# Kernel tuning notes

Hardware: AMD Instinct MI355X
Metric: run time of the kernel (lower is better)

## Reference

```python
import jax, jax.numpy as jnp
from jax import lax
import numpy as np

D_MODEL = 1024
BATCH = 8
SEQ = 4096
DEPTH = 2

CHUNK = 64
RET_HEADS = 4
RET_HEAD_DIM = 128
RET_WIDTH = RET_HEADS * RET_HEAD_DIM
RWKV_HEADS = 8
RWKV_HEAD_DIM = 64
RWKV_WIDTH = RWKV_HEADS * RWKV_HEAD_DIM
DECAY_LORA = 64
AAA_LORA = 64
MV_LORA = 32
GATE_LORA = 160
D_FF = 2816
CONV_WIDTH = 3
ROPE_BASE = 10000.0
LN_EPS = 1e-5
RET_NORM_EPS = 1e-6
LNX_EPS = 64e-5
DEEPNORM_ALPHA = (2 * DEPTH) ** 0.25
DEEPNORM_BETA = (8 * DEPTH) ** -0.25
RWKV_SHIFT_WIDTH = 3 * RWKV_WIDTH + DECAY_LORA + AAA_LORA + GATE_LORA
IN_WIDTH = 4 * RET_WIDTH + RWKV_SHIFT_WIDTH + 2 * D_MODEL


def _split(t, sizes):
    out, o = [], 0
    for s in sizes:
        out.append(t[..., o:o + s])
        o += s
    return out


def _layer_norm(x, g, b):
    xf = x.astype(jnp.float32)
    xc = xf - jnp.mean(xf, -1, keepdims=True)
    var = jnp.mean(xc * xc, -1, keepdims=True)
    return xc * lax.rsqrt(var + LN_EPS) * g.astype(jnp.float32) + b.astype(jnp.float32)


def _token_shift(z, mu):
    z_prev = jnp.pad(z[:, :-1], ((0, 0), (1, 0), (0, 0)))
    return z + mu * (z_prev - z)


def _rotary(t, pos):
    half = t.shape[-1] // 2
    inv_freq = ROPE_BASE ** (-jnp.arange(half, dtype=jnp.float32) / half)
    ang = pos[:, None] * inv_freq[None, :]
    cos = jnp.cos(ang)[None, :, None, :]
    sin = jnp.sin(ang)[None, :, None, :]
    t1, t2 = t[..., :half], t[..., half:]
    return jnp.concatenate([t1 * cos - t2 * sin, t1 * sin + t2 * cos], -1)


def _retention_core(q, k, v):
    B, S, H, Dh = q.shape
    N = S // CHUNK
    log_g = jnp.log(1.0 - 2.0 ** (-5.0 - jnp.arange(H, dtype=jnp.float32)))
    idx = jnp.arange(CHUNK, dtype=jnp.float32)
    intra_decay = jnp.exp(log_g[:, None, None] * jnp.abs(idx[:, None] - idx[None, :]))
    q_decay = jnp.exp(log_g[None, :] * (idx[:, None] + 1.0))
    k_decay = jnp.exp(log_g[None, :] * (CHUNK - 1.0 - idx[:, None]))
    chunk_decay = jnp.exp(log_g * CHUNK)
    qc = q.reshape(B, N, CHUNK, H, Dh)
    kc = k.reshape(B, N, CHUNK, H, Dh)
    vc = v.reshape(B, N, CHUNK, H, Dh)
    scores = jnp.einsum('bnchd,bnshd->bnhcs', qc, kc) * intra_decay
    intra = jnp.einsum('bnhcs,bnshd->bnchd', scores, vc)

    def step(R, inp):
        qi, ki, vi = inp
        cross = jnp.einsum('bchd,bhde->bche', qi, R) * q_decay[None, :, :, None]
        R = R * chunk_decay[None, :, None, None] + jnp.einsum(
            'bchd,bche->bhde', ki * k_decay[None, :, :, None], vi)
        return R, cross

    R0 = jnp.zeros((B, H, Dh, Dh), jnp.float32)
    xs = (jnp.moveaxis(qc, 1, 0), jnp.moveaxis(kc, 1, 0), jnp.moveaxis(vc, 1, 0))
    _, cross = lax.scan(step, R0, xs)
    cross = jnp.moveaxis(cross, 0, 1)
    return (intra + cross).reshape(B, S, H, Dh)


def _retention_branch(q, k, v, g, pos, w_o):
    B, S, _ = q.shape
    shp = (B, S, RET_HEADS, RET_HEAD_DIM)
    qh = _rotary(q.astype(jnp.float32).reshape(shp), pos)
    kh = _rotary(k.astype(jnp.float32).reshape(shp), pos) * RET_HEAD_DIM ** -0.5
    vh = v.astype(jnp.float32).reshape(shp)
    o = _retention_core(qh, kh, vh)
    o = o * lax.rsqrt(jnp.mean(o * o, -1, keepdims=True) + RET_NORM_EPS)
    o = o.reshape(B, S, RET_WIDTH) * jax.nn.silu(g.astype(jnp.float32))
    return o.astype(q.dtype) @ w_o


def _rwkv7_recurrence(r, w, k, v, a, b):
    B, S, H, N = r.shape

    def step(state, inp):
        r_t, w_t, k_t, v_t, a_t, b_t = inp
        sa = jnp.einsum('bhij,bhj->bhi', state, a_t)
        state = (state * w_t[:, :, None, :] + sa[..., None] * b_t[:, :, None, :]
                 + v_t[..., None] * k_t[:, :, None, :])
        y = jnp.einsum('bhij,bhj->bhi', state, r_t)
        return state, y

    xs = tuple(jnp.moveaxis(t, 1, 0) for t in (r, w, k, v, a, b))
    _, y = lax.scan(step, jnp.zeros((B, H, N, N), jnp.float32), xs)
    return jnp.moveaxis(y, 0, 1)


def _rwkv7_branch(z, v_first, vres, w0, w2, a0, a2, g2, k_k, k_a, r_k, lnx_g, lnx_b, w_o):
    B, S, _ = z.shape
    f32 = jnp.float32
    r, k, v, wl, al, gl = _split(z, [RWKV_WIDTH] * 3 + [DECAY_LORA, AAA_LORA, GATE_LORA])
    w_log = -jax.nn.softplus(-(w0 + jnp.tanh(wl) @ w2)) - 0.5
    decay = jnp.exp(-jnp.exp(w_log.astype(f32)))
    a = jax.nn.sigmoid(a0 + al @ a2)
    if vres is None:
        v_first = v
    else:
        vl, v0, v2 = vres
        v = v + (v_first - v) * jax.nn.sigmoid(v0 + vl @ v2)
    g = jax.nn.sigmoid(gl) @ g2

    def heads(t):
        return t.astype(f32).reshape(B, S, RWKV_HEADS, RWKV_HEAD_DIM)

    kk = heads(k * k_k)
    kk = kk / jnp.maximum(jnp.sqrt(jnp.sum(kk * kk, -1, keepdims=True)), 1e-12)
    k = k * (1.0 + (a - 1.0) * k_a)
    rh, kh, vh, ah = heads(r), heads(k), heads(v), heads(a)
    y = _rwkv7_recurrence(rh, heads(decay), kh, vh, -kk, kk * ah)
    yc = y - jnp.mean(y, -1, keepdims=True)
    yn = yc * lax.rsqrt(jnp.mean(yc * yc, -1, keepdims=True) + LNX_EPS)
    yn = yn.reshape(B, S, RWKV_WIDTH) * lnx_g + lnx_b
    bonus = jnp.sum(rh * kh * r_k, -1, keepdims=True) * vh
    y = yn + bonus.reshape(B, S, RWKV_WIDTH)
    return (y * g).astype(z.dtype) @ w_o, v_first


def _causal_dwconv(z, w, b):
    S = z.shape[1]
    zp = jnp.pad(z, ((0, 0), (CONV_WIDTH - 1, 0), (0, 0)))
    out = zp[:, 0:S] * w[0]
    for j in range(1, CONV_WIDTH):
        out = out + zp[:, j:j + S] * w[j]
    return out + b


def setup_inputs(seed: int = 0) -> dict:
    key = jax.random.key(seed)
    ks = iter(jax.random.split(key, 40))
    f32 = jnp.float32
    L, D = DEPTH, D_MODEL
    beta = DEEPNORM_BETA

    def nrm(shape, scale):
        return jax.random.normal(next(ks), shape, f32) * scale

    x = nrm((BATCH, SEQ, D), 1.0)
    col_scale = np.ones((IN_WIDTH,), np.float32)
    col_scale[2 * RET_WIDTH:3 * RET_WIDTH] = beta
    rv = 4 * RET_WIDTH + 2 * RWKV_WIDTH
    col_scale[rv:rv + RWKV_WIDTH] = beta
    w_in = nrm((L, D, IN_WIDTH), D ** -0.5) * jnp.asarray(col_scale)
    mu_shift = jax.random.uniform(next(ks), (L, RWKV_SHIFT_WIDTH), f32)
    w_vres_in = nrm((L - 1, D, MV_LORA), D ** -0.5)
    mu_vres = jax.random.uniform(next(ks), (L - 1, MV_LORA), f32)
    v0 = 1.0 + nrm((L - 1, RWKV_WIDTH), 0.1)
    v2 = nrm((L - 1, MV_LORA, RWKV_WIDTH), MV_LORA ** -0.5)
    w0 = jax.random.uniform(next(ks), (L, RWKV_WIDTH), f32, -3.0, 0.0)
    w2 = nrm((L, DECAY_LORA, RWKV_WIDTH), 0.5 * DECAY_LORA ** -0.5)
    a0 = nrm((L, RWKV_WIDTH), 0.1)
    a2 = nrm((L, AAA_LORA, RWKV_WIDTH), AAA_LORA ** -0.5)
    g2 = nrm((L, GATE_LORA, RWKV_WIDTH), GATE_LORA ** -0.5)
    k_k = 0.85 + nrm((L, RWKV_WIDTH), 0.05)
    k_a = 1.0 + nrm((L, RWKV_WIDTH), 0.05)
    r_k = nrm((L, RWKV_HEADS, RWKV_HEAD_DIM), 0.1)
    lnx_g = 1.0 + nrm((L, RWKV_WIDTH), 0.05)
    lnx_b = nrm((L, RWKV_WIDTH), 0.02)
    w_ret_o = nrm((L, RET_WIDTH, D), RET_WIDTH ** -0.5 * beta)
    w_rwkv_o = nrm((L, RWKV_WIDTH, D), RWKV_WIDTH ** -0.5 * beta)
    w_out = nrm((L, D, D), D ** -0.5 * beta)
    ln1_g = 1.0 + nrm((L, D), 0.05)
    ln1_b = nrm((L, D), 0.02)
    w_up = nrm((L, D, 2 * D_FF), D ** -0.5)
    conv_w = nrm((L, CONV_WIDTH, D_FF), CONV_WIDTH ** -0.5)
    conv_b = nrm((L, D_FF), 0.02)
    w_down = nrm((L, D_FF, D), D_FF ** -0.5 * beta)
    ln2_g = 1.0 + nrm((L, D), 0.05)
    ln2_b = nrm((L, D), 0.02)
    return {'x': x, 'w_in': w_in, 'mu_shift': mu_shift, 'w_vres_in': w_vres_in,
            'mu_vres': mu_vres, 'v0': v0, 'v2': v2, 'w0': w0, 'w2': w2, 'a0': a0,
            'a2': a2, 'g2': g2, 'k_k': k_k, 'k_a': k_a, 'r_k': r_k, 'lnx_g': lnx_g,
            'lnx_b': lnx_b, 'w_ret_o': w_ret_o, 'w_rwkv_o': w_rwkv_o, 'w_out': w_out,
            'ln1_g': ln1_g, 'ln1_b': ln1_b, 'w_up': w_up, 'conv_w': conv_w,
            'conv_b': conv_b, 'w_down': w_down, 'ln2_g': ln2_g, 'ln2_b': ln2_b}


def reference(x, w_in, mu_shift, w_vres_in, mu_vres, v0, v2, w0, w2, a0, a2, g2, k_k, k_a,
              r_k, lnx_g, lnx_b, w_ret_o, w_rwkv_o, w_out, ln1_g, ln1_b, w_up, conv_w,
              conv_b, w_down, ln2_g, ln2_b):
    dtype = x.dtype
    S = x.shape[1]
    pos = jnp.arange(S, dtype=jnp.float32)
    v_first = None
    for l in range(DEPTH):
        if l == 0:
            h = x @ w_in[0]
            vres_in = None
        else:
            h = x @ jnp.concatenate([w_in[l], w_vres_in[l - 1]], axis=1)
        q, k, v, g_ret, rw, gate_a, gate_b = _split(
            h, [RET_WIDTH] * 4 + [RWKV_SHIFT_WIDTH, D_MODEL, D_MODEL])
        if l > 0:
            vl = _token_shift(h[..., IN_WIDTH:], mu_vres[l - 1])
            vres_in = (vl, v0[l - 1], v2[l - 1])
        ret_out = _retention_branch(q, k, v, g_ret, pos, w_ret_o[l])
        rwkv_out, v_first = _rwkv7_branch(
            _token_shift(rw, mu_shift[l]), v_first, vres_in, w0[l], w2[l], a0[l], a2[l],
            g2[l], k_k[l], k_a[l], r_k[l], lnx_g[l], lnx_b[l], w_rwkv_o[l])
        mixed = jax.nn.sigmoid(gate_a) * ret_out + jax.nn.sigmoid(gate_b) * rwkv_out
        x = _layer_norm(DEEPNORM_ALPHA * x + mixed @ w_out[l], ln1_g[l], ln1_b[l]).astype(dtype)
        up = x @ w_up[l]
        gate = _causal_dwconv(up[..., :D_FF], conv_w[l], conv_b[l])
        ffn = (jax.nn.silu(gate) * up[..., D_FF:]) @ w_down[l]
        x = _layer_norm(DEEPNORM_ALPHA * x + ffn, ln2_g[l], ln2_b[l]).astype(dtype)
    return x
```

## Files before the change

### kernel.hip

```cpp
#include <hip/hip_runtime.h>
#include <hip/hip_cooperative_groups.h>
#include <cstdio>
#include <cstdint>
namespace cg = cooperative_groups;
namespace pg8 {
#define PG8_LAS __attribute__((address_space(3)))
typedef unsigned short bf16_t;
typedef short bf16x8 __attribute__((ext_vector_type(8)));
typedef float f32x4 __attribute__((ext_vector_type(4)));
typedef unsigned u32x4 __attribute__((ext_vector_type(4)));
constexpr int BM = 256, BK = 64, HALF = 128, HTB = HALF * BK * 2  , STAGE_BYTES = 8 * HTB, NXCD = 8, WGM = 8;

__host__ __device__ __forceinline__ int lds_byte(int r, int c) { const int st = (r >> 4) * 2 + (c >> 5), rr = r & 15, cc = c & 31, ob = rr * 64 + cc * 2; return st * 1024 + (ob ^ (((ob >> 9) & 1) << 5)); }
__host__ __device__ __forceinline__ void stage_rc(int b, int& R, int& C) { const int st = b / 1024, sb = b % 1024, swz = sb ^ (((sb >> 9) & 1) << 5); R = (st >> 1) * 16 + swz / 64; C = (st & 1) * 32 + (swz % 64) / 2; }
__host__ __device__ __forceinline__ int perm32(int rho) { const int n = rho >> 4, i = rho & 15; return 8 * (i >> 2) + 4 * n + (i & 3); }

struct Unit { int pm, pn; };
struct Gemm { const bf16_t* A; const bf16_t* Bt; int M, N, K, lda; };

struct StaticOrder {
    int nM, nN, nwg, G, c;
    __host__ __device__ void init(int M, int N, int G_, int c_) { nM = M / BM; nN = N / BM; nwg = nM * nN; G = G_; c = c_; }
    __host__ __device__ bool next(int i, Unit& u) const {
        const long L = (long)i * G + c; if (L >= nwg) return false;
// ... 271 lines not shown
}
__device__ __forceinline__ bool tr_seg(int& it, const float* W, int K, int N, bf16_t* WT, int drow_base, LAS float* scr, int lane) {
    const int nblk = N / 32, items = (K / 64) * nblk;
    if (it < items) { const int kb = it / nblk, nb = it % nblk; tr_block(W, N, kb * 64, nb * 32, WT, K, drow_base + nb * 32, scr, lane); return true; }
    it -= items; return false;
}
__device__ __forceinline__ const float* gin(LAS unsigned char* lds, int i);
__device__ __forceinline__ void weights_phase(LAS unsigned char* lds, int l) {
    unsigned char* wsb = (unsigned char*)gin(lds, 29);
    const int tid = otid(), lane = tid & 63, wave = tid >> 6;
    LAS float* scr = (LAS float*)(lds + wave * 8704);
    bf16_t* WB = (bf16_t*)(wsb + OFF_W);
    const int gw = obid() * 8 + wave, NGW = gridDim.x * 8;
    constexpr int NITEMS = 2960 + 16 + 256 + 256 + 512 + 2816 + 1408;
    for (int it0 = gw; it0 < NITEMS; it0 += NGW) { int it = it0;
        if (tr_seg(it, gin(lds, 1) + (size_t)l * 1024 * 5920, 1024, 5920, WB + W_WIN, 0, scr, lane)) continue;
        if (it < 16) { if (l == 1) tr_block(gin(lds, 3), 32, it * 64, 0, WB + W_WIN, 1024, 5920, scr, lane); continue; } it -= 16;
        if (tr_seg(it, gin(lds, 17) + (size_t)l * 512 * 1024, 512, 1024, WB + W_RETO, 0, scr, lane)) continue;
        if (tr_seg(it, gin(lds, 18) + (size_t)l * 512 * 1024, 512, 1024, WB + W_RWKVO, 0, scr, lane)) continue;
        if (tr_seg(it, gin(lds, 19) + (size_t)l * 1024 * 1024, 1024, 1024, WB + W_WOUT, 0, scr, lane)) continue;
        if (tr_seg(it, gin(lds, 22) + (size_t)l * 1024 * 5632, 1024, 5632, WB + W_WUP, 0, scr, lane)) continue;
        tr_seg(it, gin(lds, 25) + (size_t)l * 2816 * 1024, 2816, 1024, WB + W_WDOWN, 0, scr, lane);
    }
    const int gt = obid() * NTHR + tid, NGT = gridDim.x * NTHR;
    const int nv = 5920 + 32 * l;
    for (int i = gt; i < (6144 - nv) * 1024 / 8; i += NGT) *(u32x4*)(WB + W_WIN + (size_t)nv * 1024 + (size_t)i * 8) = (u32x4){0u, 0u, 0u, 0u};
    const float* w2 = gin(lds, 8) + (size_t)l * 64 * 512; const float* a2 = gin(lds, 10) + (size_t)l * 64 * 512; const float* v2 = gin(lds, 6); const float* g2 = gin(lds, 11) + (size_t)l * 160 * 512;
    for (int i = gt; i < 1536 * 256; i += NGT) { const int n = i >> 8, k = i & 255, kind = n >> 9, c = n & 511; float v = 0.f;
        if (kind == 0) { if (k < 64) v = w2[k * 512 + c]; }
        else if (kind == 1) { if (k >= 64 && k < 128) v = a2[(k - 64) * 512 + c]; }
        else { if (l == 1 && k >= 128 && k < 160) v = v2[(k - 128) * 512 + c]; }
        WB[W_LORA + i] = f2bf1(v); }
    for (int i = gt; i < 512 * 256; i += NGT) { const int n = i >> 8, k = i & 255; WB[W_G2T + i] = f2bf1(k < 160 ? g2[k * 512 + n] : 0.f); }
}
__device__ __forceinline__ void x_phase(const float* x, unsigned char* wsb) {
    const int gt = obid() * NTHR + otid(), NGT = gridDim.x * NTHR;
    bf16_t* XB = (bf16_t*)(wsb + OFF_XB);
    for (int i = gt; i < TT * DM / 8; i += NGT) { float f[8]; ld8f(x + (size_t)i * 8, f); *(u32x4*)(XB + (size_t)i * 8) = pack8(f); }
    unsigned* TAB = (unsigned*)(wsb + OFF_TAB);
    for (int i = gt; i < SEQ * 64; i += NGT) { const int pos = i >> 6, f = i & 63;
        const float inv = powf(10000.0f, -(float)f / 64.0f); const float ang = (float)pos * inv;
        const float c = cosf(ang), s = sinf(ang);
        const unsigned lo = __builtin_bit_cast(unsigned short, (_Float16)c), hi = __builtin_bit_cast(unsigned short, (_Float16)s);
        TAB[i] = lo | (hi << 16); }
}

__device__ __forceinline__ void ln_phase(float* X, const float* g, const float* b, bf16_t* XB) {
    const int tid_ = otid(); const int lane = tid_ & 63, wave = tid_ >> 6;
    const int gw = obid() * 8 + wave, NGW = gridDim.x * 8;
    f32x4 gv[4], bv[4];
#pragma unroll
    for (int j = 0; j < 4; ++j) { gv[j] = *(const f32x4*)(g + 4 * lane + 256 * j); bv[j] = *(const f32x4*)(b + 4 * lane + 256 * j); }
    for (int m = gw; m < TT; m += NGW) {
        f32x4* xr = (f32x4*)(X + (size_t)m * DM) + lane;
        f32x4 v[4]; float s = 0.f;
#pragma unroll
        for (int j = 0; j < 4; ++j) { v[j] = xr[64 * j]; s += (v[j].x + v[j].y) + (v[j].z + v[j].w); }
        const float mean = wave_sum(s) * (1.f / DM); float s2 = 0.f;
#pragma unroll
        for (int j = 0; j < 4; ++j) { v[j] = v[j] - mean; s2 += (v[j].x * v[j].x + v[j].y * v[j].y) + (v[j].z * v[j].z + v[j].w * v[j].w); }
        const float rstd = rsqrtf(wave_sum(s2) * (1.f / DM) + 1e-5f);
#pragma unroll
        for (int j = 0; j < 4; ++j) { const f32x4 o = v[j] * rstd * gv[j] + bv[j]; xr[64 * j] = o;
            if (XB) { unsigned lo = cvt_pk_bf16(o.x, o.y), hi = cvt_pk_bf16(o.z, o.w); *(unsigned long long*)(XB + (size_t)m * DM + 4 * lane + 256 * j) = (unsigned long long)lo | ((unsigned long long)hi << 32); } }
    }
}

__device__ __forceinline__ void act_phase(bf16_t* UP, const float* cw, const float* cb) {
    const int gt = obid() * NTHR + otid(), NGT = gridDim.x * NTHR;
    for (int i = gt; i < TT * (DFF / 8); i += NGT) { const int m = i / (DFF / 8), j = (i % (DFF / 8)) * 8; const int t = m & (SEQ - 1);
        bf16_t* row = UP + (size_t)m * UPP;
        float g0[8], g1[8], g2[8], vv[8], w0[8], w1[8], w2[8], bb[8], o[8];
        unpack8(ldg16(row + j), g0); unpack8(ldg16(row + DFF + j), vv);
        if (t >= 1) unpack8(ldg16(row - UPP + j), g1); else {
#pragma unroll
            for (int e = 0; e < 8; ++e) g1[e] = 0.f; }
        if (t >= 2) unpack8(ldg16(row - 2 * UPP + j), g2); else {
#pragma unroll
            for (int e = 0; e < 8; ++e) g2[e] = 0.f; }
        ld8f(cw + j, w0); ld8f(cw + DFF + j, w1); ld8f(cw + 2 * DFF + j, w2); ld8f(cb + j, bb);
#pragma unroll
        for (int e = 0; e < 8; ++e) { const float cv = w0[e] * g2[e] + w1[e] * g1[e] + w2[e] * g0[e] + bb[e]; o[e] = siluf_(cv) * vv[e]; }
        *(u32x4*)(row + DFF + j) = pack8(o); }
}

__device__ __forceinline__ void la_phase(bf16_t* H, bf16_t* LA, bf16_t* KS, bf16_t* VF, const float* mu, const float* muv, int layer) {
    const int gt = obid() * NTHR + otid(), NGT = gridDim.x * NTHR;
    const int per_tok = layer ? 192 : 256;
    for (int i = gt; i < TT * per_tok; i += NGT) { const int m = i / per_tok, gi = i % per_tok; const int t = m & (SEQ - 1);
        int src = -1, mode = 0; const float* mup = mu; bf16_t* dst;
        if (gi < 64) { const int c = gi * 8; dst = LA + (size_t)m * 512 + c;
            if (c < 64) { src = HRW + 1536 + c; mup = mu + 1536 + c; mode = 1; }
            else if (c < 128) { src = HRW + 1600 + (c - 64); mup = mu + 1600 + (c - 64); }
            else if (c < 160) { if (layer) { src = HVL + (c - 128); mup = muv + (c - 128); } }
            else if (c >= 256 && c < 416) { src = HRW + 1664 + (c - 256); mup = mu + 1664 + (c - 256); mode = 2; }
        } else if (gi < 128) { const int c = (gi - 64) * 8; src = HRW + c; mup = mu + c; dst = H + (size_t)m * HP + C_RS + c; }
        else if (gi < 192) { const int c = (gi - 128) * 8; src = HRW + 512 + c; mup = mu + 512 + c; dst = KS + (size_t)m * 512 + c; }
        else { const int c = (gi - 192) * 8; src = HRW + 1024 + c; mup = mu + 1024 + c; dst = VF + (size_t)m * 512 + c; }
        float o[8];
        if (src < 0) {
#pragma unroll
            for (int e = 0; e < 8; ++e) o[e] = 0.f;
        } else {
            const bf16_t* hr = H + (size_t)m * HP + src; float cur[8], prv[8], m8[8];
            unpack8(ldg16(hr), cur); ld8f(mup, m8);
            if (t > 0) unpack8(ldg16(hr - HP), prv); else {
#pragma unroll
                for (int e = 0; e < 8; ++e) prv[e] = 0.f; }
#pragma unroll
            for (int e = 0; e < 8; ++e) { const float z = cur[e] + m8[e] * (prv[e] - cur[e]); o[e] = mode == 1 ? tanhf(z) : (mode == 2 ? sigmoidf_(z) : z); }
        }
        *(u32x4*)dst = pack8(o); }
}

__device__ __forceinline__ void post_phase(bf16_t* H, const bf16_t* VF, const float* stats, const float* bonus, const float* lnx_g, const float* lnx_b) {
    const int gt = obid() * NTHR + otid(), NGT = gridDim.x * NTHR;
    for (int i = gt; i < TT * 64; i += NGT) { const int m = i >> 6, c = (i & 63) * 8, hd = c >> 6;
        bf16_t* hr = H + (size_t)m * HP;
        float y[8], g[8], v[8], st[8], lg[8], lb[8], o[8];
        unpack8(ldg16(hr + C_Y + c), y); unpack8(ldg16(hr + C_G + c), g); unpack8(ldg16(VF + (size_t)m * 512 + c), v); ld8f(stats + ((size_t)m * 8 + hd) * 8, st); ld8f(lnx_g + c, lg); ld8f(lnx_b + c, lb);
        const float bon = bonus[(size_t)m * 8 + hd];
        const float mean = (st[0] + st[2] + st[4] + st[6]) * (1.0f / 64.0f); const float var = fmaxf((st[1] + st[3] + st[5] + st[7]) * (1.0f / 64.0f) - mean * mean, 0.f);
        const float rstd = rsqrtf(var + 64e-5f);
#pragma unroll
        for (int e = 0; e < 8; ++e) o[e] = ((y[e] - mean) * rstd * lg[e] + lb[e] + bon * v[e]) * g[e];
        *(u32x4*)(hr + C_Y + c) = pack8(o); }
}

__device__ __forceinline__ float tab_cos(unsigned u) { return (float)__builtin_bit_cast(_Float16, (unsigned short)(u & 0xffffu)); }
__device__ __forceinline__ float tab_sin(unsigned u) { return (float)__builtin_bit_cast(_Float16, (unsigned short)(u >> 16)); }
__device__ __forceinline__ void rot_pair(const u32x4 lo_raw, const u32x4 hi_raw, const u32x4 t0, const u32x4 t1, float scale, float (&lo)[8], float (&hi)[8]) {
    float a[8], b[8]; unpack8(lo_raw, a); unpack8(hi_raw, b);
    const unsigned tb[8] = {t0.x, t0.y, t0.z, t0.w, t1.x, t1.y, t1.z, t1.w};
#pragma unroll
    for (int e = 0; e < 8; ++e) { const float c = tab_cos(tb[e]), s = tab_sin(tb[e]); lo[e] = (a[e] * c - b[e] * s) * scale; hi[e] = (a[e] * s + b[e] * c) * scale; }
}
__device__ __forceinline__ void ret_state_phase(const bf16_t* H, bf16_t* RB, const unsigned* TAB, LAS unsigned char* lds) {
    const int tid = otid(), lane = tid & 63, wave = tid >> 6, fr = lane & 15, fq = lane >> 4;
    LAS bf16_t* KT = (LAS bf16_t*)lds;
    LAS bf16_t* VT = (LAS bf16_t*)(lds + 2 * 128 * 72 * 2);
    for (int u = obid(); u < 256; u += gridDim.x) {
        const int b = u >> 5, hh = (u >> 3) & 3, es = u & 7;
        const float log_g = __logf(1.0f - exp2f(-5.0f - (float)hh)); const float cdec = __expf(log_g * 64.0f);
        const int c = tid >> 3, dg = tid & 7, d0 = dg * 8;
        const float ksc = 0.08838834764831845f * __expf(log_g * (float)(63 - c));
        const bf16_t* kbase = H + (size_t)(b * SEQ + c) * HP + HK + hh * 128 + d0;
        const bf16_t* vbase = H + (size_t)(b * SEQ + (tid >> 1)) * HP + HV + hh * 128 + es * 16 + (tid & 1) * 8;
        const unsigned* tbase = TAB + (size_t)c * 64 + d0;
        u32x4 k_lo, k_hi, t0, t1, vr = (u32x4){0u, 0u, 0u, 0u};
        k_lo = ldg16(kbase); k_hi = ldg16(kbase + 64); t0 = ldg16(tbase); t1 = ldg16(tbase + 4); if (tid < 128) vr = ldg16(vbase);
        f32x4 acc = (f32x4){0.f, 0.f, 0.f, 0.f};
        bf16_t* rout = RB + ((size_t)((b * 4 + hh) * 64) * 128 + es * 16 + fr) * 128 + wave * 16 + 4 * fq;
        for (int n = 0; n < 64; ++n) {
            const int buf = n & 1; LAS bf16_t* kt = KT + buf * 128 * 72; LAS bf16_t* vt = VT + buf * 16 * 72;
            { float lo[8], hi[8]; rot_pair(k_lo, k_hi, t0, t1, ksc, lo, hi);
#pragma unroll
              for (int e = 0; e < 8; ++e) { kt[(d0 + e) * 72 + c] = f2bf1(lo[e]); kt[(64 + d0 + e) * 72 + c] = f2bf1(hi[e]); } }
            if (tid < 128) { const unsigned w4[4] = {vr.x, vr.y, vr.z, vr.w}; const int cc = tid >> 1, e0 = (tid & 1) * 8;
#pragma unroll
                for (int e = 0; e < 4; ++e) { vt[(e0 + 2 * e) * 72 + cc] = (bf16_t)(w4[e] & 0xffffu); vt[(e0 + 2 * e + 1) * 72 + cc] = (bf16_t)(w4[e] >> 16); } }
            if (n + 1 < 64) { const size_t adv = (size_t)(n + 1) * 64 * HP; k_lo = ldg16(kbase + adv); k_hi = ldg16(kbase + adv + 64); t0 = ldg16(tbase + (size_t)(n + 1) * 64 * 64); t1 = ldg16(tbase + (size_t)(n + 1) * 64 * 64 + 4); if (tid < 128) vr = ldg16(vbase + adv); }
            __syncthreads();
            { unsigned lo = cvt_pk_bf16(acc[0], acc[1]), hi = cvt_pk_bf16(acc[2], acc[3]); *(unsigned long long*)(rout + (size_t)n * 128 * 128) = (unsigned long long)lo | ((unsigned long long)hi << 32); }
            acc = acc * cdec;
#pragma unroll
            for (int ks = 0; ks < 2; ++ks) { const bf16x8 a = *(const LAS bf16x8*)(kt + (wave * 16 + fr) * 72 + ks * 32 + fq * 8); const bf16x8 bb = *(const LAS bf16x8*)(vt + fr * 72 + ks * 32 + fq * 8);
                acc = __builtin_amdgcn_mfma_f32_16x16x32_bf16(a, bb, acc, 0, 0, 0); }
        }
        __syncthreads();
    }
}
__device__ __forceinline__ void ret_out_phase(bf16_t* H, const bf16_t* RB, const unsigned* TAB, LAS unsigned char* lds) {
    const int tid = otid(), lane = tid & 63, wave = tid >> 6, fr = lane & 15, fq = lane >> 4;
    LAS bf16_t* Qs = (LAS bf16_t*)lds;
    LAS bf16_t* Ks = (LAS bf16_t*)(lds + 17408);
    LAS bf16_t* VT = (LAS bf16_t*)(lds + 34816);
    LAS bf16_t* Ps = (LAS bf16_t*)(lds + 34816 + 18432);
    LAS float* SS = (LAS float*)(lds + 34816 + 18432 + 9216);
    for (int u = obid(); u < 2048; u += gridDim.x) {
        const int n = u & 63, hh = (u >> 6) & 3, b = u >> 8;
        const float log_g = __logf(1.0f - exp2f(-5.0f - (float)hh));
        __syncthreads();
        {
            const int c = tid >> 3, dg = tid & 7, d0 = dg * 8; const size_t m = (size_t)b * SEQ + n * 64 + c;
            const bf16_t* hr = H + m * HP + hh * 128;
            const unsigned* tb = TAB + (size_t)(n * 64 + c) * 64 + d0; const u32x4 t0 = ldg16(tb), t1 = ldg16(tb + 4);
            float lo[8], hi[8];
            rot_pair(ldg16(hr + HQ + d0), ldg16(hr + HQ + 64 + d0), t0, t1, 1.0f, lo, hi);
            *(LAS u32x4*)(Qs + c * 136 + d0) = pack8(lo); *(LAS u32x4*)(Qs + c * 136 + 64 + d0) = pack8(hi);
            rot_pair(ldg16(hr + HK + d0), ldg16(hr + HK + 64 + d0), t0, t1, 0.08838834764831845f, lo, hi);
            *(LAS u32x4*)(Ks + c * 136 + d0) = pack8(lo); *(LAS u32x4*)(Ks + c * 136 + 64 + d0) = pack8(hi);
            const u32x4 v0 = ldg16(hr + HV + dg * 16), v1 = ldg16(hr + HV + dg * 16 + 8);
            const unsigned w8[8] = {v0.x, v0.y, v0.z, v0.w, v1.x, v1.y, v1.z, v1.w};
#pragma unroll
            for (int e = 0; e < 8; ++e) { VT[(dg * 16 + 2 * e) * 72 + c] = (bf16_t)(w8[e] & 0xffffu); VT[(dg * 16 + 2 * e + 1) * 72 + c] = (bf16_t)(w8[e] >> 16); }
        }
        bf16x8 rx[4];
        { const bf16_t* rb = RB + ((size_t)((b * 4 + hh) * 64 + n) * 128 + wave * 16 + fr) * 128 + fq * 8;
#pragma unroll
          for (int ks = 0; ks < 4; ++ks) rx[ks] = *(const bf16x8*)(rb + ks * 32); }
        __syncthreads();
        { const int mb = wave & 3, nb0 = 2 * (wave >> 2);
          f32x4 s0 = (f32x4){0.f, 0.f, 0.f, 0.f}, s1 = s0;
#pragma unroll
          for (int ks = 0; ks < 4; ++ks) { const bf16x8 a = *(const LAS bf16x8*)(Qs + (mb * 16 + fr) * 136 + ks * 32 + fq * 8);
              const bf16x8 b0 = *(const LAS bf16x8*)(Ks + (nb0 * 16 + fr) * 136 + ks * 32 + fq * 8), b1 = *(const LAS bf16x8*)(Ks + ((nb0 + 1) * 16 + fr) * 136 + ks * 32 + fq * 8);
              s0 = __builtin_amdgcn_mfma_f32_16x16x32_bf16(a, b0, s0, 0, 0, 0); s1 = __builtin_amdgcn_mfma_f32_16x16x32_bf16(a, b1, s1, 0, 0, 0); }
#pragma unroll
          for (int r = 0; r < 4; ++r) { const int cc = mb * 16 + 4 * fq + r; const int sA = nb0 * 16 + fr, sB = sA + 16;
              const float dA = __expf(log_g * fabsf((float)(cc - sA))), dB = __expf(log_g * fabsf((float)(cc - sB)));
              Ps[cc * 72 + sA] = f2bf1(s0[r] * dA); Ps[cc * 72 + sB] = f2bf1(s1[r] * dB); } }
        f32x4 o[4];
#pragma unroll
        for (int mb = 0; mb < 4; ++mb) { o[mb] = (f32x4){0.f, 0.f, 0.f, 0.f};
#pragma unroll
            for (int ks = 0; ks < 4; ++ks) { const bf16x8 a = *(const LAS bf16x8*)(Qs + (mb * 16 + fr) * 136 + ks * 32 + fq * 8); o[mb] = __builtin_amdgcn_mfma_f32_16x16x32_bf16(a, rx[ks], o[mb], 0, 0, 0); }
#pragma unroll
            for (int r = 0; r < 4; ++r) o[mb][r] *= __expf(log_g * (float)(mb * 16 + 4 * fq + r + 1)); }
        __syncthreads();
#pragma unroll
        for (int mb = 0; mb < 4; ++mb)
#pragma unroll
            for (int ks = 0; ks < 2; ++ks) { const bf16x8 a = *(const LAS bf16x8*)(Ps + (mb * 16 + fr) * 72 + ks * 32 + fq * 8); const bf16x8 bb = *(const LAS bf16x8*)(VT + (wave * 16 + fr) * 72 + ks * 32 + fq * 8);
                o[mb] = __builtin_amdgcn_mfma_f32_16x16x32_bf16(a, bb, o[mb], 0, 0, 0); }
#pragma unroll
        for (int mb = 0; mb < 4; ++mb)
#pragma unroll
            for (int r = 0; r < 4; ++r) { const float ss = row16_sum(o[mb][r] * o[mb][r]); if (fr == 0) SS[(mb * 16 + 4 * fq + r) * 8 + wave] = ss; }
        __syncthreads();
#pragma unroll
        for (int mb = 0; mb < 4; ++mb)
#pragma unroll
            for (int r = 0; r < 4; ++r) { const int cc = mb * 16 + 4 * fq + r; const f32x4 p0 = *(const LAS f32x4*)(SS + cc * 8), p1 = *(const LAS f32x4*)(SS + cc * 8 + 4);
                const float tot = (p0.x + p0.y) + (p0.z + p0.w) + (p1.x + p1.y) + (p1.z + p1.w); const float rinv = rsqrtf(tot * (1.0f / 128.0f) + 1e-6f);
                bf16_t* hr = H + ((size_t)b * SEQ + n * 64 + cc) * HP + hh * 128 + wave * 16 + fr;
                const float g = bflo((unsigned)hr[HG]);
                hr[C_RETIN] = f2bf1(o[mb][r] * rinv * siluf_(g)); }
    }
    __syncthreads();
}

__device__ __forceinline__ void scan_phase(bf16_t* H, const bf16_t* KS, bf16_t* VF, float* stats, float* bonus, const float* k_k, const float* k_a, const float* r_k, const float* muv, int layer, LAS unsigned char* lds) {
    const int tid = otid(), lane = tid & 63, wave = tid >> 6;
    LAS float* PB = (LAS float*)lds;
    LAS float* VB = (LAS float*)(lds + 81920);
    LAS float* SC = (LAS float*)(lds + 81920 + 4096);
    LAS float* YB = (LAS float*)(lds + 81920 + 4096 + 512);
    for (int u = obid(); u < 256; u += gridDim.x) {
        const int bh = u >> 2, part = u & 3, b = bh >> 3, hd = bh & 7, i0 = part * 16;
        __syncthreads();
        if (wave >= 4) {
            const int hid = tid - 256, t = hid >> 3, jg = hid & 7, col = hd * 64 + jg * 8;
            float kk8[8], ka8[8], rk8[8]; ld8f(k_k + col, kk8); ld8f(k_a + col, ka8); ld8f(r_k + col, rk8);
            for (int c = -1; c <= 128; ++c) {
                if (c >= 1) {
                    const int ob = (c - 1) & 1; const size_t m = (size_t)b * SEQ + (c - 1) * 32 + t;
                    const float y0 = YB[(ob * 32 + t) * 16 + 2 * jg], y1 = YB[(ob * 32 + t) * 16 + 2 * jg + 1];
                    *(unsigned*)(H + m * HP + C_Y + hd * 64 + i0 + 2 * jg) = cvt_pk_bf16(y0, y1);
                    float s = y0 + y1, q = y0 * y0 + y1 * y1;
                    s += __shfl_xor(s, 1); q += __shfl_xor(q, 1); s += __shfl_xor(s, 2); q += __shfl_xor(q, 2); s += __shfl_xor(s, 4); q += __shfl_xor(q, 4);
                    if (jg == 0) { float* sp = stats + ((m * 8 + hd) * 4 + part) * 2; sp[0] = s; sp[1] = q; }
                }
                if (c + 1 < 128) {
                    const int nb = (c + 1) & 1; const size_t m = (size_t)b * SEQ + (c + 1) * 32 + t;
                    const bf16_t* hr = H + m * HP + col;
                    float r8[8], l8[8], a8[8], k8[8];
                    unpack8(ldg16(hr + C_RS), r8); unpack8(ldg16(hr + C_LD), l8); unpack8(ldg16(hr + C_AA), a8); unpack8(ldg16(KS + m * 512 + col), k8);
                    float kkv[8], ssq = 0.f;
#pragma unroll
                    for (int e = 0; e < 8; ++e) { kkv[e] = k8[e] * kk8[e]; ssq += kkv[e] * kkv[e]; }
                    ssq += __shfl_xor(ssq, 1); ssq += __shfl_xor(ssq, 2); ssq += __shfl_xor(ssq, 4);
                    const float inv = 1.0f / fmaxf(sqrtf(ssq), 1e-12f);
                    float na[8], wr[8], w[8], bb[8], kt[8]; float br = 0.f, kr = 0.f, bo = 0.f;
#pragma unroll
                    for (int e = 0; e < 8; ++e) { const float kn = kkv[e] * inv; w[e] = __expf(l8[e]); kt[e] = k8[e] * (1.0f + (a8[e] - 1.0f) * ka8[e]); bb[e] = kn * a8[e]; na[e] = -kn; wr[e] = w[e] * r8[e];
                        br += bb[e] * r8[e]; kr += kt[e] * r8[e]; bo += r8[e] * kt[e] * rk8[e]; }
                    br += __shfl_xor(br, 1); kr += __shfl_xor(kr, 1); bo += __shfl_xor(bo, 1); br += __shfl_xor(br, 2); kr += __shfl_xor(kr, 2); bo += __shfl_xor(bo, 2); br += __shfl_xor(br, 4); kr += __shfl_xor(kr, 4); bo += __shfl_xor(bo, 4);
                    LAS float* pb = PB + ((nb * 32 + t) * 16 + 2 * jg) * 20;
#pragma unroll
                    for (int h2 = 0; h2 < 2; ++h2) { LAS f32x4* q4 = (LAS f32x4*)(pb + h2 * 20);
                        q4[0] = (f32x4){na[4 * h2], na[4 * h2 + 1], na[4 * h2 + 2], na[4 * h2 + 3]}; q4[1] = (f32x4){wr[4 * h2], wr[4 * h2 + 1], wr[4 * h2 + 2], wr[4 * h2 + 3]};
                        q4[2] = (f32x4){w[4 * h2], w[4 * h2 + 1], w[4 * h2 + 2], w[4 * h2 + 3]}; q4[3] = (f32x4){bb[4 * h2], bb[4 * h2 + 1], bb[4 * h2 + 2], bb[4 * h2 + 3]};
                        q4[4] = (f32x4){kt[4 * h2], kt[4 * h2 + 1], kt[4 * h2 + 2], kt[4 * h2 + 3]}; }
                    if (jg < 2) { float v8[8]; const int vc = hd * 64 + i0 + jg * 8; unpack8(ldg16(VF + m * 512 + vc), v8);
                        if (layer) { float cur[8], prv[8], sg[8], m8[8]; const bf16_t* hv = H + m * HP; unpack8(ldg16(hv + HRW + 1024 + vc), cur); unpack8(ldg16(hv + C_Y + vc), sg); ld8f(muv + vc, m8);
                            if ((c + 1) * 32 + t > 0) unpack8(ldg16(hv - HP + HRW + 1024 + vc), prv); else {
#pragma unroll
                                for (int e = 0; e < 8; ++e) prv[e] = 0.f; }
#pragma unroll
                            for (int e = 0; e < 8; ++e) { const float z = cur[e] + m8[e] * (prv[e] - cur[e]); v8[e] = z + (v8[e] - z) * sg[e]; }
                            *(u32x4*)(VF + m * 512 + vc) = pack8(v8); unpack8(pack8(v8), v8); }
                        LAS f32x4* vp = (LAS f32x4*)(VB + (nb * 32 + t) * 16 + jg * 8);
                        vp[0] = (f32x4){v8[0], v8[1], v8[2], v8[3]}; vp[1] = (f32x4){v8[4], v8[5], v8[6], v8[7]}; }
                    if (jg == 0) { SC[(nb * 32 + t) * 2] = br; SC[(nb * 32 + t) * 2 + 1] = kr; if (part == 0) bonus[m * 8 + hd] = bo; }
                }
                if (c < 128) __syncthreads();
            }
        } else {
            const int il = wave * 4 + (lane >> 4), q = lane & 15;
            f32x4 s = (f32x4){0.f, 0.f, 0.f, 0.f};
            __syncthreads();
            for (int c = 0; c < 128; ++c) {
                const int buf = c & 1; const LAS float* pb = PB + (buf * 32 * 16 + q) * 20; const LAS float* vb = VB + buf * 32 * 16 + il; const LAS float* sc = SC + buf * 64; LAS float* yb = YB + buf * 32 * 16 + il;
#pragma unroll 4
                for (int t = 0; t < 32; ++t) {
                    const LAS f32x4* p4 = (const LAS f32x4*)(pb + t * 320);
                    const f32x4 na = p4[0], wr = p4[1], w = p4[2], bb = p4[3], kt = p4[4];
                    const float vi = vb[t * 16]; const float br = sc[2 * t], kr = sc[2 * t + 1];
                    float pa = (s.x * na.x + s.y * na.y) + (s.z * na.z + s.w * na.w);
                    float py = (s.x * wr.x + s.y * wr.y) + (s.z * wr.z + s.w * wr.w);
                    const f32x4 uu = kt * vi;
                    const float sa = row16_sum(pa), sy = row16_sum(py);
                    s = s * w + (bb * sa + uu);
                    if (q == 0) yb[t * 16] = sy + sa * br + vi * kr;
                }
                __syncthreads();
            }
        }
    }
    __syncthreads();
}

constexpr int PT_OFF = 131072;
__device__ __forceinline__ const float* gin(LAS unsigned char* lds, int i) { const unsigned long long v = ((volatile LAS unsigned long long*)(lds + PT_OFF))[i];
    const unsigned lo = __builtin_amdgcn_readfirstlane((unsigned)v), hi = __builtin_amdgcn_readfirstlane((unsigned)(v >> 32)); return (const float*)(((unsigned long long)hi << 32) | lo); }
__global__ void __launch_bounds__(NTHR) mega_fwd(Params p) {
    extern __shared__ __attribute__((aligned(16))) unsigned char lds_raw[];
    LAS unsigned char* lds = (LAS unsigned char*)lds_raw;
    cg::grid_group grid = cg::this_grid();
    if (threadIdx.x == 0) { volatile LAS unsigned long long* PT = (volatile LAS unsigned long long*)(lds + PT_OFF);
#pragma unroll
        for (int i = 0; i < 28; ++i) PT[i] = (unsigned long long)p.in[i];
        PT[28] = (unsigned long long)p.out; PT[29] = (unsigned long long)p.ws; }
    __syncthreads();
#define WSP ((unsigned char*)gin(lds, 29))
#define OUTP ((float*)gin(lds, 28))
#define P_TAB ((unsigned*)(WSP + OFF_TAB))
#define P_BONUS ((float*)(WSP + OFF_BONUS))
#define P_STATS ((float*)(WSP + OFF_STATS))
#define P_WB ((bf16_t*)(WSP + OFF_W))
#define P_VF ((bf16_t*)(WSP + OFF_VF))
#define P_XB ((bf16_t*)(WSP + OFF_XB))
#define P_H ((bf16_t*)(WSP + OFF_H))
#define P_KS (P_XB + (size_t)TT * 512)


#ifndef NO_W
        weights_phase(lds, 0);
#endif

#ifndef NO_X
        x_phase(gin(lds, 0), WSP);
#endif

    grid.sync();
#pragma unroll 1
    for (int l = 0; l < 2; ++l) {

#ifndef NO_G1
        { EpiStore E{lds, HP, 5920 + 32 * l, 0}; run_gemm(lds, P_XB, 1024, P_WB + W_WIN, 6144, 1024, E); }
#endif

        grid.sync();

#ifndef NO_RS
        ret_state_phase(P_H, P_XB, P_TAB, lds);
#endif

        grid.sync();

#ifndef NO_RO
        ret_out_phase(P_H, P_XB, P_TAB, lds);
#endif

        grid.sync();

#ifndef NO_LA
        la_phase(P_H, P_XB, P_KS, P_VF, gin(lds, 2) + l * 1824, gin(lds, 4), l);
#endif

        grid.sync();

#ifndef NO_G5
        { EpiLora E{lds, l}; run_gemm(lds, P_XB, 512, P_WB + W_LORA, 1536, 256, E); }
#endif

#ifndef NO_G7
        { EpiStore E{lds, HP, 512, C_G}; run_gemm(lds, P_XB + 256, 512, P_WB + W_G2T, 512, 256, E); }
#endif

        grid.sync();

#ifndef NO_SCAN
        scan_phase(P_H, P_KS, P_VF, P_STATS, P_BONUS, gin(lds, 12) + l * 512, gin(lds, 13) + l * 512, gin(lds, 14) + l * 512, gin(lds, 2) + l * 1824 + 1024, l, lds);
#endif

        grid.sync();

#ifndef NO_POST
        post_phase(P_H, P_VF, P_STATS, P_BONUS, gin(lds, 15) + l * 512, gin(lds, 16) + l * 512);
#endif

        grid.sync();

#ifndef NO_G8
        { EpiMerge E{lds, HGA, 0}; run_gemm(lds, P_H + C_RETIN, HP, P_WB + W_RETO, 1024, 512, E); }
#endif


#ifndef NO_G9
        { EpiMerge E{lds, HGB, 1}; run_gemm(lds, P_H + C_Y, HP, P_WB + W_RWKVO, 1024, 512, E); }
#endif

        grid.sync();

#ifndef NO_G10
        { EpiResid E{lds, l == 0 ? 1 : 0}; run_gemm(lds, P_XB, 1024, P_WB + W_WOUT, 1024, 1024, E); }
#endif

        grid.sync();

#ifndef NO_LN1
        ln_phase(OUTP, gin(lds, 20) + l * 1024, gin(lds, 21) + l * 1024, P_XB);
#endif

        grid.sync();

#ifndef NO_G12
        { EpiStore E{lds, UPP, UPP, 0}; run_gemm(lds, P_XB, 1024, P_WB + W_WUP, UPP, 1024, E); }
#endif

        grid.sync();

#ifndef NO_ACT
        act_phase(P_H, gin(lds, 23) + (size_t)l * 3 * DFF, gin(lds, 24) + (size_t)l * DFF);
#endif

        grid.sync();

#ifndef NO_G14
        { EpiResid E{lds, 0}; run_gemm(lds, P_H + DFF, UPP, P_WB + W_WDOWN, 1024, DFF, E); }
#endif

        grid.sync();

#ifndef NO_LN2
        ln_phase(OUTP, gin(lds, 26) + l * 1024, gin(lds, 27) + l * 1024, l == 0 ? P_XB : (bf16_t*)nullptr);
#endif

        if (l == 0) {
#ifndef NO_W1
        weights_phase(lds, 1);
#endif
 grid.sync(); }
    }
}

extern "C" void kernel_launch(void* const* d_in, const int* in_sizes, int n_in, void* d_out, int out_size, void* d_ws, size_t ws_size, hipStream_t stream) {
    static int grid = 0;
    if (grid == 0) {
        if (n_in != 28 || ws_size < WS_END) { fprintf(stderr, "kernel_launch: unexpected n_in %d or ws_size %zu (need %zu)\n", n_in, ws_size, (size_t)WS_END); grid = -1; return; }
        int dev = 0, cus = 0, per_cu = 0;
        hipGetDevice(&dev); hipDeviceGetAttribute(&cus, hipDeviceAttributeMultiprocessorCount, dev);
        hipFuncSetAttribute((const void*)mega_fwd, hipFuncAttributeMaxDynamicSharedMemorySize, LDS_BYTES);
        hipOccupancyMaxActiveBlocksPerMultiprocessor(&per_cu, (const void*)mega_fwd, NTHR, LDS_BYTES);
        if (per_cu < 1) { fprintf(stderr, "kernel_launch: occupancy query says %d blocks/CU\n", per_cu); grid = -1; return; }
        grid = cus;
    }
    if (grid < 0) return;
    Params p{};
    for (int i = 0; i < 28; ++i) p.in[i] = (const float*)d_in[i];
    p.out = (float*)d_out; p.ws = (unsigned char*)d_ws;
    void* args[] = {&p};
    hipError_t e = hipLaunchCooperativeKernel((const void*)mega_fwd, dim3(grid), dim3(NTHR), args, LDS_BYTES, stream);
    if (e != hipSuccess) fprintf(stderr, "cooperative launch failed: %s (grid %d)\n", hipGetErrorString(e), grid);
}
```

Before: 6.473 ms.

## Replace cooperative grid.sync with hierarchical per-XCD atomic barrier

Swaps most cooperative-groups grid syncs for a custom two-level barrier: workgroups first meet on a per-XCD counter, then one representative per XCD meets at a top-level counter. Per-XCD membership counts are discovered at launch and cached in LDS, and a timeout escape is added. The aim is to cut cross-die atomic traffic at each of the many phase boundaries. A memset before each launch zeroes the barrier words, and the scan inner loop is fully unrolled with the next step's LDS loads prefetched one step ahead. Risks are a barrier-word region that overlaps the workspace, a timeout path that could silently break correctness, and extra debug DBL_ macros left in.

```diff
diff --git a/kernel.hip b/kernel.hip
--- a/kernel.hip
+++ b/kernel.hip
@@ -597,20 +597,92 @@
             __syncthreads();
             for (int c = 0; c < 128; ++c) {
                 const int buf = c & 1; const LAS float* pb = PB + (buf * 32 * 16 + q) * 20; const LAS float* vb = VB + buf * 32 * 16 + il; const LAS float* sc = SC + buf * 64; LAS float* yb = YB + buf * 32 * 16 + il;
-#pragma unroll 4
+                struct Stp { f32x4 na, wr, w, bb, kt; float vi, br, kr; };
+#define LDSTEP(S, tt) { const LAS f32x4* p4 = (const LAS f32x4*)(pb + (tt) * 320); S.na = p4[0]; S.wr = p4[1]; S.w = p4[2]; S.bb = p4[3]; S.kt = p4[4]; S.vi = vb[(tt) * 16]; \
+                        const pg8::f32x2 s2_ = *(const LAS pg8::f32x2*)(sc + 2 * (tt)); S.br = s2_.x; S.kr = s2_.y; }
+                Stp cur; LDSTEP(cur, 0);
+#pragma unroll
                 for (int t = 0; t < 32; ++t) {
-                    const LAS f32x4* p4 = (const LAS f32x4*)(pb + t * 320);
-                    const f32x4 na = p4[0], wr = p4[1], w = p4[2], bb = p4[3], kt = p4[4];
-                    const float vi = vb[t * 16]; const float br = sc[2 * t], kr = sc[2 * t + 1];
-                    float pa = (s.x * na.x + s.y * na.y) + (s.z * na.z + s.w * na.w);
-                    float py = (s.x * wr.x + s.y * wr.y) + (s.z * wr.z + s.w * wr.w);
-                    const f32x4 uu = kt * vi;
+                    Stp nxt; if (t + 1 < 32) LDSTEP(nxt, t + 1) else nxt = cur;
+                    float pa = (s.x * cur.na.x + s.y * cur.na.y) + (s.z * cur.na.z + s.w * cur.na.w);
+                    float py = (s.x * cur.wr.x + s.y * cur.wr.y) + (s.z * cur.wr.z + s.w * cur.wr.w);
+                    const f32x4 uu = cur.kt * cur.vi; const float vk = cur.vi * cur.kr;
                     const float sa = row16_sum(pa), sy = row16_sum(py);
-                    s = s * w + (bb * sa + uu);
-                    if (q == 0) yb[t * 16] = sy + sa * br + vi * kr;
+                    s = s * cur.w + (cur.bb * sa + uu);
+                    if (q == 0) yb[t * 16] = sy + sa * cur.br + vk;
+                    cur = nxt;
                 }
+#undef LDSTEP
                 __syncthreads();
             }
+        }
+    }
+    __syncthreads();
+}
+
+#define XB_TMO      128
+#define XB_XCNT(j)  (256  + 64 * (j))
+#define XB_XSUB(j)  (1280 + 64 * (j))
+#define XB_XGEN(j)  (2304 + 64 * (j))
+#define XB_TOP      3328
+#define XB_TOPGEN   3392
+#define XCD_BAR_WORDS 3456
+#define XB_SPIN_CAP (1u << 18)
+
+__device__ __forceinline__ unsigned xb_ld(unsigned* p)              { return __hip_atomic_load(p, __ATOMIC_RELAXED, __HIP_MEMORY_SCOPE_AGENT); }
+__device__ __forceinline__ unsigned xb_add(unsigned* p, unsigned v) { return __hip_atomic_fetch_add(p, v, __ATOMIC_RELAXED, __HIP_MEMORY_SCOPE_AGENT); }
+__device__ __forceinline__ unsigned xb_xcc_id() { return (unsigned)__builtin_amdgcn_s_getreg((3 << 11) | 20) & 0xFu; }
+#define XB_SPIN(cond, bar) do { unsigned _sp = 0; while (cond) { __builtin_amdgcn_s_sleep(1); \
+    if ((++_sp & 255u) == 0u) { if (xb_ld(&(bar)[XB_TMO])) break; if (_sp > XB_SPIN_CAP) { atomicAdd(&(bar)[XB_TMO], 1u); break; } } } } while (0)
+
+struct XcdBarrier {
+    unsigned* bar; unsigned x;
+    volatile LAS unsigned* st;
+};
+
+__device__ __forceinline__ XcdBarrier xcd_barrier_post(unsigned* bar, volatile LAS unsigned* st) {
+    XcdBarrier b; b.bar = bar; b.x = xb_xcc_id(); b.st = st;
+    if (threadIdx.x == 0) (void)xb_add(&bar[XB_XCNT(b.x)], 1u);
+    return b;
+}
+__device__ __forceinline__ void xcd_barrier_complete(unsigned* bar, unsigned x, unsigned& nloc, unsigned& nx) {
+    const unsigned G = gridDim.x * gridDim.y * gridDim.z;
+    unsigned sum, cnt, mine, sp = 0u;
+    for (;;) {
+        sum = 0u; cnt = 0u; mine = 0u;
+#pragma unroll
+        for (unsigned j = 0; j < 16; ++j) { const unsigned c = xb_ld(&bar[XB_XCNT(j)]); sum += c; cnt += (c > 0u) ? 1u : 0u; mine = (j == x) ? c : mine; }
+        if (sum == G) break;
+        __builtin_amdgcn_s_sleep(1);
+        if ((++sp & 255u) == 0u) { if (xb_ld(&bar[XB_TMO])) break; if (sp > XB_SPIN_CAP) { atomicAdd(&bar[XB_TMO], 1u); break; } }
+    }
+    nloc = mine > 0u ? mine : 1u; nx = cnt > 0u ? cnt : 1u;
+}
+
+__device__ __forceinline__ void xcd_barrier(const XcdBarrier& b) {
+    asm volatile("s_waitcnt vmcnt(0)" ::: "memory");
+    __syncthreads();
+    if (threadIdx.x == 0) {
+        unsigned* bar = b.bar;
+        __builtin_amdgcn_s_waitcnt(0);
+        unsigned nloc = b.st[0], nx = b.st[1];
+        if (nloc == 0u) { xcd_barrier_complete(bar, b.x, nloc, nx); b.st[0] = nloc; b.st[1] = nx; }
+        const unsigned old = xb_add(&bar[XB_XSUB(b.x)], 1u);
+        const unsigned gen = old / nloc;
+        if (old + 1u == (gen + 1u) * nloc) {
+            __builtin_amdgcn_fence(__ATOMIC_RELEASE, "agent");
+            asm volatile("s_waitcnt vmcnt(0)" ::: "memory");
+            const unsigned og = xb_add(&bar[XB_TOP], 1u);
+            const unsigned tg = og / nx;
+            if (og + 1u == (tg + 1u) * nx) xb_add(&bar[XB_TOPGEN], 1u);
+            else XB_SPIN(xb_ld(&bar[XB_TOPGEN]) == tg, bar);
+            __builtin_amdgcn_fence(__ATOMIC_ACQUIRE, "agent");
+            xb_add(&bar[XB_XGEN(b.x)], 1u);
+            asm volatile("s_waitcnt vmcnt(0)" ::: "memory");
+        } else {
+            XB_SPIN(xb_ld(&bar[XB_XGEN(b.x)]) == gen, bar);
+            __builtin_amdgcn_fence(__ATOMIC_ACQUIRE, "agent");
+            asm volatile("s_waitcnt vmcnt(0)" ::: "memory");
         }
     }
     __syncthreads();
@@ -626,10 +698,14 @@
     if (threadIdx.x == 0) { volatile LAS unsigned long long* PT = (volatile LAS unsigned long long*)(lds + PT_OFF);
 #pragma unroll
         for (int i = 0; i < 28; ++i) PT[i] = (unsigned long long)p.in[i];
-        PT[28] = (unsigned long long)p.out; PT[29] = (unsigned long long)p.ws; }
+        PT[28] = (unsigned long long)p.out; PT[29] = (unsigned long long)p.ws;
+        ((volatile LAS unsigned*)(lds + PT_OFF + 512))[0] = 0u; ((volatile LAS unsigned*)(lds + PT_OFF + 512))[1] = 0u; }
     __syncthreads();
-#define WSP ((unsigned char*)gin(lds, 29))
-#define OUTP ((float*)gin(lds, 28))
+    (void)xcd_barrier_post((unsigned*)p.ws, (volatile LAS unsigned*)(lds + PT_OFF + 512));
+#define OL ({ LAS unsigned char* q_ = lds; asm volatile("" : "+s"(q_)); q_; })
+#define GSYNC() do { XcdBarrier b_; b_.bar = (unsigned*)gin(OL, 29); b_.x = xb_xcc_id(); b_.st = (volatile LAS unsigned*)(OL + PT_OFF + 512); xcd_barrier(b_); } while (0)
+#define WSP ((unsigned char*)gin(OL, 29))
+#define OUTP ((float*)gin(OL, 28))
 #define P_TAB ((unsigned*)(WSP + OFF_TAB))
 #define P_BONUS ((float*)(WSP + OFF_BONUS))
 #define P_STATS ((float*)(WSP + OFF_STATS))
@@ -641,11 +717,11 @@
 
 
 #ifndef NO_W
-        weights_phase(lds, 0);
+        weights_phase(OL, 0);
 #endif
 
 #ifndef NO_X
-        x_phase(gin(lds, 0), WSP);
+        x_phase(gin(OL, 0), WSP);
 #endif
 
     grid.sync();
@@ -653,101 +729,128 @@
     for (int l = 0; l < 2; ++l) {
 
 #ifndef NO_G1
-        { EpiStore E{lds, HP, 5920 + 32 * l, 0}; run_gemm(lds, P_XB, 1024, P_WB + W_WIN, 6144, 1024, E); }
-#endif
-
-        grid.sync();
+        { EpiStore E{OL, HP, 5920 + 32 * l, 0}; run_gemm(OL, P_XB, 1024, P_WB + W_WIN, 6144, 1024, E); }
+#ifdef DBL_G1
+        { GSYNC(); { EpiStore E{OL, HP, 5920 + 32 * l, 0}; run_gemm(OL, P_XB, 1024, P_WB + W_WIN, 6144, 1024, E); } }
+#endif
+
+#endif
+
+        GSYNC();
 
 #ifndef NO_RS
-        ret_state_phase(P_H, P_XB, P_TAB, lds);
-#endif
-
-        grid.sync();
+        ret_state_phase(P_H, P_XB, P_TAB, OL);
+#ifdef DBL_RS
+        { GSYNC(); ret_state_phase(P_H, P_XB, P_TAB, OL); }
+#endif
+
+#endif
+
+        GSYNC();
 
 #ifndef NO_RO
-        ret_out_phase(P_H, P_XB, P_TAB, lds);
-#endif
-
-        grid.sync();
+        ret_out_phase(P_H, P_XB, P_TAB, OL);
+#endif
+
+        GSYNC();
 
 #ifndef NO_LA
-        la_phase(P_H, P_XB, P_KS, P_VF, gin(lds, 2) + l * 1824, gin(lds, 4), l);
-#endif
-
-        grid.sync();
+        la_phase(P_H, P_XB, P_KS, P_VF, gin(OL, 2) + l * 1824, gin(OL, 4), l);
+#ifdef DBL_LA
+        { GSYNC(); la_phase(P_H, P_XB, P_KS, P_VF, gin(OL, 2) + l * 1824, gin(OL, 4), l); }
+#endif
+
+#endif
+
+        GSYNC();
 
 #ifndef NO_G5
-        { EpiLora E{lds, l}; run_gemm(lds, P_XB, 512, P_WB + W_LORA, 1536, 256, E); }
+        { EpiLora E{OL, l}; run_gemm(OL, P_XB, 512, P_WB + W_LORA, 1536, 256, E); }
 #endif
 
 #ifndef NO_G7
-        { EpiStore E{lds, HP, 512, C_G}; run_gemm(lds, P_XB + 256, 512, P_WB + W_G2T, 512, 256, E); }
-#endif
-
-        grid.sync();
+        { EpiStore E{OL, HP, 512, C_G}; run_gemm(OL, P_XB + 256, 512, P_WB + W_G2T, 512, 256, E); }
+#endif
+
+        GSYNC();
 
 #ifndef NO_SCAN
-        scan_phase(P_H, P_KS, P_VF, P_STATS, P_BONUS, gin(lds, 12) + l * 512, gin(lds, 13) + l * 512, gin(lds, 14) + l * 512, gin(lds, 2) + l * 1824 + 1024, l, lds);
-#endif
-
-        grid.sync();
+        scan_phase(P_H, P_KS, P_VF, P_STATS, P_BONUS, gin(OL, 12) + l * 512, gin(OL, 13) + l * 512, gin(OL, 14) + l * 512, gin(OL, 2) + l * 1824 + 1024, l, OL);
+#ifdef DBL_SCAN
+        if (l == 0) { GSYNC(); scan_phase(P_H, P_KS, P_VF, P_STATS, P_BONUS, gin(OL, 12) + l * 512, gin(OL, 13) + l * 512, gin(OL, 14) + l * 512, gin(OL, 2) + l * 1824 + 1024, l, OL); }
+#endif
+
+#endif
+
+        GSYNC();
 
 #ifndef NO_POST
-        post_phase(P_H, P_VF, P_STATS, P_BONUS, gin(lds, 15) + l * 512, gin(lds, 16) + l * 512);
-#endif
-
-        grid.sync();
+        post_phase(P_H, P_VF, P_STATS, P_BONUS, gin(OL, 15) + l * 512, gin(OL, 16) + l * 512);
+#endif
+
+        GSYNC();
 
 #ifndef NO_G8
-        { EpiMerge E{lds, HGA, 0}; run_gemm(lds, P_H + C_RETIN, HP, P_WB + W_RETO, 1024, 512, E); }
+        { EpiMerge E{OL, HGA, 0}; run_gemm(OL, P_H + C_RETIN, HP, P_WB + W_RETO, 1024, 512, E); }
 #endif
 
 
 #ifndef NO_G9
-        { EpiMerge E{lds, HGB, 1}; run_gemm(lds, P_H + C_Y, HP, P_WB + W_RWKVO, 1024, 512, E); }
-#endif
-
-        grid.sync();
+        { EpiMerge E{OL, HGB, 1}; run_gemm(OL, P_H + C_Y, HP, P_WB + W_RWKVO, 1024, 512, E); }
+#endif
+
+        GSYNC();
 
 #ifndef NO_G10
-        { EpiResid E{lds, l == 0 ? 1 : 0}; run_gemm(lds, P_XB, 1024, P_WB + W_WOUT, 1024, 1024, E); }
-#endif
-
-        grid.sync();
+        { EpiResid E{OL, l == 0 ? 1 : 0}; run_gemm(OL, P_XB, 1024, P_WB + W_WOUT, 1024, 1024, E); }
+#endif
+
+        GSYNC();
 
 #ifndef NO_LN1
-        ln_phase(OUTP, gin(lds, 20) + l * 1024, gin(lds, 21) + l * 1024, P_XB);
-#endif
-
-        grid.sync();
+        ln_phase(OUTP, gin(OL, 20) + l * 1024, gin(OL, 21) + l * 1024, P_XB);
+#endif
+
+        GSYNC();
 
 #ifndef NO_G12
-        { EpiStore E{lds, UPP, UPP, 0}; run_gemm(lds, P_XB, 1024, P_WB + W_WUP, UPP, 1024, E); }
-#endif
-
-        grid.sync();
+        { EpiStore E{OL, UPP, UPP, 0}; run_gemm(OL, P_XB, 1024, P_WB + W_WUP, UPP, 1024, E); }
+#ifdef DBL_G12
+        { GSYNC(); { EpiStore E{OL, UPP, UPP, 0}; run_gemm(OL, P_XB, 1024, P_WB + W_WUP, UPP, 1024, E); } }
+#endif
+
+#endif
+
+        GSYNC();
 
 #ifndef NO_ACT
-        act_phase(P_H, gin(lds, 23) + (size_t)l * 3 * DFF, gin(lds, 24) + (size_t)l * DFF);
-#endif
-
-        grid.sync();
+        act_phase(P_H, gin(OL, 23) + (size_t)l * 3 * DFF, gin(OL, 24) + (size_t)l * DFF);
+#endif
+
+        GSYNC();
 
 #ifndef NO_G14
-        { EpiResid E{lds, 0}; run_gemm(lds, P_H + DFF, UPP, P_WB + W_WDOWN, 1024, DFF, E); }
-#endif
-
-        grid.sync();
+        { EpiResid E{OL, 0}; run_gemm(OL, P_H + DFF, UPP, P_WB + W_WDOWN, 1024, DFF, E); }
+#endif
+
+        GSYNC();
 
 #ifndef NO_LN2
-        ln_phase(OUTP, gin(lds, 26) + l * 1024, gin(lds, 27) + l * 1024, l == 0 ? P_XB : (bf16_t*)nullptr);
+        ln_phase(OUTP, gin(OL, 26) + l * 1024, gin(OL, 27) + l * 1024, l == 0 ? P_XB : (bf16_t*)nullptr);
 #endif
 
         if (l == 0) {
 #ifndef NO_W1
-        weights_phase(lds, 1);
-#endif
- grid.sync(); }
+        weights_phase(OL, 1);
+#ifdef DBL_W
+        { GSYNC(); weights_phase(OL, 1); }
+#endif
+
+#endif
+ GSYNC(); }
+#ifdef DBL_SYNC
+        for (int zz = 0; zz < 20; ++zz) GSYNC();
+#endif
     }
 }
 
@@ -763,6 +866,7 @@
         grid = cus;
     }
     if (grid < 0) return;
+    if (hipMemsetAsync(d_ws, 0, 16384, stream) != hipSuccess) { fprintf(stderr, "memset failed\n"); return; }
     Params p{};
     for (int i = 0; i < 28; ++i) p.in[i] = (const float*)d_in[i];
     p.out = (float*)d_out; p.ws = (unsigned char*)d_ws;
```

Result: faster. 5.360 ms (-17.2%).
